# Kernel tuning notes

Measured on AMD Instinct MI355X. Metric: run time of the kernel, lower is better.

## Reference

```python
import jax, jax.numpy as jnp
from jax import lax
import numpy as np


D_MODEL = 1024
BATCH = 4
SEQ = 4096
DEPTH = 4

D_MIX = D_MODEL
D_CONV = D_MIX // 4
D_CONF = D_MIX // 4
D_DN = D_MIX // 2
DN_HEADS = 4
DN_HEAD_DIM = D_DN // DN_HEADS
SHORT_CONV_W = 3
CONF_CONV_W = 31
DN_CONV_W = 4
DN_CHUNK = 64
D_FF = ((8 * D_MODEL + 3 * 256 - 1) // (3 * 256)) * 256
IN_COLS = 3 * D_CONV + 2 * D_CONF + 4 * D_DN + 2 * DN_HEADS
N_MOD = 6
EPS = 1e-6


def rmsnorm(x, g):
    xf = x.astype(jnp.float32)
    y = xf * lax.rsqrt(jnp.mean(xf * xf, axis=-1, keepdims=True) + EPS)
    return y.astype(x.dtype) * g


def layernorm(x, g, b):
    xf = x.astype(jnp.float32)
    mu = jnp.mean(xf, axis=-1, keepdims=True)
    var = jnp.mean(jnp.square(xf - mu), axis=-1, keepdims=True)
    return ((xf - mu) * lax.rsqrt(var + 1e-5)).astype(x.dtype) * g + b


def causal_dwconv(x, w):
    K, C = w.shape
    xp = jnp.pad(x, ((0, 0), (K - 1, 0), (0, 0)))
    return lax.conv_general_dilated(xp, w[:, None, :].astype(x.dtype), window_strides=(1,), padding='VALID',
                                    dimension_numbers=('NWC', 'WIO', 'NWC'), feature_group_count=C)


def l2norm(x):
    return x * lax.rsqrt(jnp.sum(x * x, axis=-1, keepdims=True) + EPS)


def chunk_gated_delta_rule(q, k, v, g, beta):
    Bsz, T, H, Dk = q.shape
    C = DN_CHUNK
    N = T // C
    def to_chunks(t):
        return t.reshape(Bsz, N, C, H, -1).transpose(0, 3, 1, 2, 4)
    q = to_chunks(q) * (Dk ** -0.5)
    k = to_chunks(k)
    v = to_chunks(v)
    beta = beta.reshape(Bsz, N, C, H).transpose(0, 3, 1, 2)
    g = jnp.cumsum(g.reshape(Bsz, N, C, H).transpose(0, 3, 1, 2), axis=-1)
    causal = jnp.tril(jnp.ones((C, C), dtype=bool))
    strict = jnp.tril(jnp.ones((C, C), dtype=bool), -1)
    diff = g[..., :, None] - g[..., None, :]
    decay = jnp.where(causal, jnp.exp(jnp.where(causal, diff, 0.0)), 0.0)
    k_beta = k * beta[..., None]
    v_beta = v * beta[..., None]
    Lm = jnp.where(strict, jnp.einsum('bhncd,bhnsd->bhncs', k_beta, k) * decay, 0.0)
    eye = jnp.eye(C, dtype=q.dtype)
    Tm = lax.linalg.triangular_solve(eye + Lm, jnp.broadcast_to(eye, Lm.shape), left_side=True,
                                     lower=True, unit_diagonal=True)
    u = jnp.einsum('bhncs,bhnse->bhnce', Tm, v_beta)
    w = jnp.einsum('bhncs,bhnsd->bhncd', Tm, k_beta * jnp.exp(g)[..., None])
    qk = jnp.where(causal, jnp.einsum('bhncd,bhnsd->bhncs', q, k) * decay, 0.0)

    def step(S, inp):
        q_i, k_i, u_i, w_i, g_i, qk_i = inp
        v_new = u_i - jnp.einsum('bhcd,bhde->bhce', w_i, S)
        o = (jnp.einsum('bhcd,bhde->bhce', q_i * jnp.exp(g_i)[..., None], S)
             + jnp.einsum('bhcs,bhse->bhce', qk_i, v_new))
        g_last = g_i[..., -1]
        S = (S * jnp.exp(g_last)[..., None, None]
             + jnp.einsum('bhcd,bhce->bhde', k_i * jnp.exp(g_last[..., None] - g_i)[..., None], v_new))
        return S, o

    xs = tuple(jnp.moveaxis(t, 2, 0) for t in (q, k, u, w, g, qk))
    S0 = jnp.zeros((Bsz, H, Dk, v.shape[-1]), jnp.float32)
    _, o = lax.scan(step, S0, xs)
    return o.transpose(1, 0, 3, 2, 4).reshape(Bsz, T, H, -1)


def setup_inputs(seed: int = 0) -> dict:
    key = jax.random.key(seed)
    ks = jax.random.split(key, 24)
    f32 = jnp.float32
    def nrm(k, shape, scale):
        return jax.random.normal(k, shape, f32) * scale
    L, D = DEPTH, D_MODEL
    dt = jax.random.uniform(ks[13], (L, DN_HEADS), f32, minval=1e-3, maxval=0.1)
    return {
        'x': nrm(ks[0], (BATCH, SEQ, D), 1.0),
        'c': nrm(ks[1], (BATCH, D), 1.0),
        'w_ada': nrm(ks[2], (L, D, N_MOD * D), 0.5 * D ** -0.5),
        'b_ada': nrm(ks[3], (L, N_MOD * D), 0.02),
        'norm_mix_g': 1.0 + nrm(ks[4], (L, D), 0.02),
        'norm_ffn_g': 1.0 + nrm(ks[5], (L, D), 0.02),
        'w_in': nrm(ks[6], (L, D, IN_COLS), D ** -0.5),
        'conv_a_w': nrm(ks[7], (L, SHORT_CONV_W, D_CONV), SHORT_CONV_W ** -0.5),
        'conf_dw_w': nrm(ks[8], (L, CONF_CONV_W, D_CONF), CONF_CONV_W ** -0.5),
        'conf_dw_b': nrm(ks[9], (L, D_CONF), 0.02),
        'conf_ln_g': 1.0 + nrm(ks[10], (L, D_CONF), 0.02),
        'conf_ln_b': nrm(ks[11], (L, D_CONF), 0.02),
        'dn_conv_w': nrm(ks[12], (L, DN_CONV_W, 3 * D_DN), DN_CONV_W ** -0.5),
        'dn_a_log': jnp.log(jax.random.uniform(ks[14], (L, DN_HEADS), f32, minval=1.0, maxval=16.0)),
        'dn_dt_bias': dt + jnp.log(-jnp.expm1(-dt)),
        'dn_norm_g': 1.0 + nrm(ks[15], (L, DN_HEAD_DIM), 0.02),
        'w_out': nrm(ks[16], (L, D_MIX, D), D_MIX ** -0.5),
        'w_ffn_in': nrm(ks[17], (L, D, 2 * D_FF), D ** -0.5),
        'w_ffn_out': nrm(ks[18], (L, D_FF, D), D_FF ** -0.5),
        'final_norm_g': 1.0 + nrm(ks[19], (D,), 0.02),
    }


def reference(x, c, w_ada, b_ada, norm_mix_g, norm_ffn_g, w_in, conv_a_w, conf_dw_w, conf_dw_b,
              conf_ln_g, conf_ln_b, dn_conv_w, dn_a_log, dn_dt_bias, dn_norm_g, w_out,
              w_ffn_in, w_ffn_out, final_norm_g):
    Bsz, T, _ = x.shape
    c_act = jax.nn.silu(c)
    sizes = [D_CONV] * 3 + [D_CONF] * 2 + [D_DN] * 4 + [DN_HEADS] * 2
    split_idx = np.cumsum(sizes)[:-1].tolist()
    for l in range(DEPTH):
        mod = (c_act @ w_ada[l] + b_ada[l])[:, None, :]
        sh1, sc1, g1, sh2, sc2, g2 = jnp.split(mod, N_MOD, axis=-1)

        h = rmsnorm(x, norm_mix_g[l]) * (1.0 + sc1) + sh1
        proj = h @ w_in[l]
        (a_b, a_c, a_v, b_a, b_g, c_q, c_k, c_v, c_z, c_alpha, c_beta) = jnp.split(proj, split_idx, axis=-1)

        y_a = a_b * causal_dwconv(a_c * a_v, conv_a_w[l])

        u = b_a * jax.nn.sigmoid(b_g)
        u = causal_dwconv(u, conf_dw_w[l]) + conf_dw_b[l]
        y_b = jax.nn.silu(layernorm(u, conf_ln_g[l], conf_ln_b[l]))

        qkv = jax.nn.silu(causal_dwconv(jnp.concatenate([c_q, c_k, c_v], axis=-1), dn_conv_w[l]))
        q, k, v = jnp.split(qkv.astype(jnp.float32), 3, axis=-1)
        q = l2norm(q.reshape(Bsz, T, DN_HEADS, DN_HEAD_DIM))
        k = l2norm(k.reshape(Bsz, T, DN_HEADS, DN_HEAD_DIM))
        v = v.reshape(Bsz, T, DN_HEADS, DN_HEAD_DIM)
        gdec = -jnp.exp(dn_a_log[l].astype(jnp.float32)) * jax.nn.softplus(
            c_alpha.astype(jnp.float32) + dn_dt_bias[l].astype(jnp.float32))
        beta = jax.nn.sigmoid(c_beta.astype(jnp.float32))
        o = chunk_gated_delta_rule(q, k, v, gdec, beta).astype(x.dtype)
        z = c_z.reshape(Bsz, T, DN_HEADS, DN_HEAD_DIM)
        y_c = (rmsnorm(o, dn_norm_g[l]) * jax.nn.silu(z)).reshape(Bsz, T, D_DN)

        mix = jnp.concatenate([y_a, y_b, y_c], axis=-1) @ w_out[l]
        x = x + g1 * mix

        h = rmsnorm(x, norm_ffn_g[l]) * (1.0 + sc2) + sh2
        gate, up = jnp.split(h @ w_ffn_in[l], 2, axis=-1)
        x = x + g2 * ((jax.nn.silu(gate) * up) @ w_ffn_out[l])
    return rmsnorm(x, final_norm_g)
```

## Files before the change

### kernel.hip

```cpp
#include <hip/hip_runtime.h>
#include <hip/hip_cooperative_groups.h>
#include <cstdio>
namespace cg = cooperative_groups;

#ifndef ONE_LAUNCH
#define ONE_LAUNCH 1
#endif
#ifndef REPEAT_MASK
#define REPEAT_MASK 0
#endif

#define LAS __attribute__((address_space(3)))
typedef unsigned short bf16_t;
typedef short bf16x8 __attribute__((ext_vector_type(8)));
typedef float f32x4 __attribute__((ext_vector_type(4)));
typedef float f32x2 __attribute__((ext_vector_type(2)));
typedef unsigned u32x4 __attribute__((ext_vector_type(4)));
typedef unsigned u32x2 __attribute__((ext_vector_type(2)));
typedef __bf16 nbf16x2 __attribute__((ext_vector_type(2)));

constexpr int MTOK = 16384, DM = 1024, NL = 4, NB = 4, SEQ = 4096;
constexpr int NIN = 3336, NINP = 3584, DFF = 2816, NF1 = 2 * DFF, NMOD = 6 * DM;
constexpr int LDS_BYTES = 131072 + 64 + 6144, LDS_BAR_OFF = 131072, LDS_CW_OFF = 131072 + 64;
constexpr int NPH = 2 + 7 * NL;

constexpr size_t SZ_WIN = (size_t)NL * NINP * DM * 2, SZ_WOUT = (size_t)NL * DM * DM * 2, SZ_WF1 = (size_t)NL * NF1 * DM * 2, SZ_WF2 = (size_t)NL * DM * DFF * 2;
constexpr size_t WS_WIN = 0, WS_WOUT = WS_WIN + SZ_WIN, WS_WF1 = WS_WOUT + SZ_WOUT, WS_WF2 = WS_WF1 + SZ_WF1;
constexpr size_t WS_MOD = WS_WF2 + SZ_WF2;
constexpr size_t WS_ALAST = WS_MOD + (size_t)NL * NB * NMOD * 4;
constexpr size_t WS_H = WS_ALAST + 4096;
constexpr size_t WS_YCAT = WS_H + (size_t)MTOK * DM * 2;
constexpr size_t WS_PROJ = WS_YCAT + (size_t)MTOK * DM * 2;
constexpr int ITEM_BYTES = 90112, OFF_W = 0, OFF_Q = 16384, OFF_KT = 32768, OFF_QK = 49152, OFF_U = 57344;
constexpr size_t WS_DELTA = WS_PROJ + (size_t)MTOK * NINP * 2;
constexpr size_t WS_BAR = WS_DELTA + (size_t)1024 * ITEM_BYTES;
constexpr size_t WS_END = WS_BAR + 16384;

struct P {
    const float *x, *c, *w_ada, *b_ada, *norm_mix_g, *norm_ffn_g, *w_in, *conv_a_w, *conf_dw_w, *conf_dw_b, *conf_ln_g, *conf_ln_b,
        *dn_conv_w, *dn_a_log, *dn_dt_bias, *dn_norm_g, *w_out, *w_ffn_in, *w_ffn_out, *final_norm_g;
    float* out; unsigned char* ws; int ph_lo, ph_hi;
};

__device__ __forceinline__ float bf2f(bf16_t v) { return __uint_as_float(((unsigned)v) << 16); }
__device__ __forceinline__ unsigned pk2(float a, float b) { f32x2 v = {a, b}; nbf16x2 r = __builtin_convertvector(v, nbf16x2); return __builtin_bit_cast(unsigned, r); }
__device__ __forceinline__ bf16_t f2bf(float a) { return (bf16_t)(pk2(a, 0.f) & 0xffffu); }
__device__ __forceinline__ float lo16(unsigned w) { return __uint_as_float(w << 16); }
__device__ __forceinline__ float hi16(unsigned w) { return __uint_as_float(w & 0xffff0000u); }
__device__ __forceinline__ float sigmoid_f(float v) { return __builtin_amdgcn_rcpf(1.f + __expf(-v)); }
__device__ __forceinline__ float silu_f(float v) { return v * sigmoid_f(v); }
__device__ __forceinline__ float wave_sum(float v) {
#pragma unroll
    for (int o = 32; o; o >>= 1) v += __shfl_xor(v, o);
    return v;
}
__device__ __forceinline__ void unpack8(const u32x4 w, float (&f)[8]) {
    f[0] = lo16(w.x); f[1] = hi16(w.x); f[2] = lo16(w.y); f[3] = hi16(w.y); f[4] = lo16(w.z); f[5] = hi16(w.z); f[6] = lo16(w.w); f[7] = hi16(w.w);
}
__device__ __forceinline__ u32x4 pack8(const float (&f)[8]) { u32x4 w; w.x = pk2(f[0], f[1]); w.y = pk2(f[2], f[3]); w.z = pk2(f[4], f[5]); w.w = pk2(f[6], f[7]); return w; }
#define MFMA16(a, b, c) __builtin_amdgcn_mfma_f32_16x16x32_bf16((a), (b), (c), 0, 0, 0)

namespace pg8 {
constexpr int BM = 256, BK = 64, HALF = 128, HTB = HALF * BK * 2, STAGE_BYTES = 8 * HTB, NXCD = 8, WGM = 8;
__host__ __device__ __forceinline__ int lds_byte(int r, int c) { const int st = (r >> 4) * 2 + (c >> 5), rr = r & 15, cc = c & 31, ob = rr * 64 + cc * 2; return st * 1024 + (ob ^ (((ob >> 9) & 1) << 5)); }
__host__ __device__ __forceinline__ void stage_rc(int b, int& R, int& C) { const int st = b / 1024, sb = b % 1024, swz = sb ^ (((sb >> 9) & 1) << 5); R = (st >> 1) * 16 + swz / 64; C = (st & 1) * 32 + (swz % 64) / 2; }
__host__ __device__ __forceinline__ int perm32(int rho) { const int n = rho >> 4, i = rho & 15; return 8 * (i >> 2) + 4 * n + (i & 3); }
struct Unit { int pm, pn; };
struct Gemm { const bf16_t* A; const bf16_t* Bt; int M, N, K; };
struct StaticOrder {
    int nM, nN, nwg, G, c;
    __device__ void init(int M, int N, int G_, int c_) { nM = M / BM; nN = N / BM; nwg = nM * nN; G = G_; c = c_; }
    __device__ bool next(int i, Unit& u) const {
        const long L = (long)i * G + c; if (L >= nwg) return false;
        int wgid = (int)L; { const int q = nwg / NXCD, r = nwg % NXCD, xcd = wgid % NXCD, off = wgid / NXCD; wgid = (xcd < r ? xcd * (q + 1) : r * (q + 1) + (xcd - r) * q) + off; }
        const int nig = WGM * nN, gid = wgid / nig, fm = gid * WGM, gsz = (nM - fm) < WGM ? (nM - fm) : WGM;
        u.pm = fm + ((wgid % nig) % gsz); u.pn = (wgid % nig) / gsz; return true;
    }
// ... 220 lines not shown
    }
}

__device__ __forceinline__ void phase_norm(const int tidx, const float* xin, const float* g, const float* modl, int shoff, int scoff, bf16_t* hout) {
    const int wave = tidx >> 6, lane = tidx & 63;
    for (int row0 = (blockIdx.x * 8 + wave) * 2; row0 < MTOK; row0 += gridDim.x * 16) {
        const int b = row0 >> 12;
        f32x4 v[2][4], gg[4], sc[4], sh[4];
#pragma unroll
        for (int rr = 0; rr < 2; ++rr)
#pragma unroll
            for (int i = 0; i < 4; ++i) v[rr][i] = *(const f32x4*)(xin + (size_t)(row0 + rr) * DM + i * 256 + lane * 4);
#pragma unroll
        for (int i = 0; i < 4; ++i) { const int k = i * 256 + lane * 4;
            gg[i] = *(const f32x4*)(g + k); sc[i] = *(const f32x4*)(modl + (size_t)b * NMOD + scoff + k); sh[i] = *(const f32x4*)(modl + (size_t)b * NMOD + shoff + k); }
#pragma unroll
        for (int rr = 0; rr < 2; ++rr) {
            float ss = 0.f;
#pragma unroll
            for (int i = 0; i < 4; ++i) ss += v[rr][i][0] * v[rr][i][0] + v[rr][i][1] * v[rr][i][1] + v[rr][i][2] * v[rr][i][2] + v[rr][i][3] * v[rr][i][3];
            ss = wave_sum(ss);
            const float rinv = rsqrtf(ss * (1.f / DM) + 1e-6f);
#pragma unroll
            for (int i = 0; i < 4; ++i) { const int k = i * 256 + lane * 4;
                const f32x4 y = v[rr][i] * rinv * gg[i] * (sc[i] + 1.f) + sh[i];
                u32x2 w; w.x = pk2(y[0], y[1]); w.y = pk2(y[2], y[3]);
                *(u32x2*)(hout + (size_t)(row0 + rr) * DM + k) = w; }
        }
    }
}
__device__ __forceinline__ void phase_final(const int tidx, float* x, const float* g) {
    const int wave = tidx >> 6, lane = tidx & 63;
    for (int row0 = (blockIdx.x * 8 + wave) * 2; row0 < MTOK; row0 += gridDim.x * 16) {
        f32x4 v[2][4], gg[4];
#pragma unroll
        for (int rr = 0; rr < 2; ++rr)
#pragma unroll
            for (int i = 0; i < 4; ++i) v[rr][i] = *(const f32x4*)(x + (size_t)(row0 + rr) * DM + i * 256 + lane * 4);
#pragma unroll
        for (int i = 0; i < 4; ++i) gg[i] = *(const f32x4*)(g + i * 256 + lane * 4);
#pragma unroll
        for (int rr = 0; rr < 2; ++rr) {
            float ss = 0.f;
#pragma unroll
            for (int i = 0; i < 4; ++i) ss += v[rr][i][0] * v[rr][i][0] + v[rr][i][1] * v[rr][i][1] + v[rr][i][2] * v[rr][i][2] + v[rr][i][3] * v[rr][i][3];
            ss = wave_sum(ss);
            const float rinv = rsqrtf(ss * (1.f / DM) + 1e-6f);
#pragma unroll
            for (int i = 0; i < 4; ++i) *(f32x4*)(x + (size_t)(row0 + rr) * DM + i * 256 + lane * 4) = v[rr][i] * rinv * gg[i];
        }
    }
}


__device__ __forceinline__ void norm_panel(const int tidx, const float* xin, const float* g, const float* modl, int shoff, int scoff, bf16_t* hout, int rbeg, int nrows) {
    const int wave = tidx >> 6, lane = tidx & 63;
    const int b = rbeg >> 12;
    f32x4 gg[4], sc[4], sh[4];
#pragma unroll
    for (int i = 0; i < 4; ++i) { const int k = i * 256 + lane * 4;
        gg[i] = *(const f32x4*)(g + k); sc[i] = *(const f32x4*)(modl + (size_t)b * NMOD + scoff + k); sh[i] = *(const f32x4*)(modl + (size_t)b * NMOD + shoff + k); }
    for (int row0 = rbeg + wave * 2; row0 < rbeg + nrows; row0 += 16) {
        f32x4 v[2][4];
#pragma unroll
        for (int rr = 0; rr < 2; ++rr)
#pragma unroll
            for (int i = 0; i < 4; ++i) v[rr][i] = *(const f32x4*)(xin + (size_t)(row0 + rr) * DM + i * 256 + lane * 4);
#pragma unroll
        for (int rr = 0; rr < 2; ++rr) {
            float ss = 0.f;
#pragma unroll
            for (int i = 0; i < 4; ++i) ss += v[rr][i][0] * v[rr][i][0] + v[rr][i][1] * v[rr][i][1] + v[rr][i][2] * v[rr][i][2] + v[rr][i][3] * v[rr][i][3];
            ss = wave_sum(ss);
            const float rinv = rsqrtf(ss * (1.f / DM) + 1e-6f);
#pragma unroll
            for (int i = 0; i < 4; ++i) { const int k = i * 256 + lane * 4;
                const f32x4 y = v[rr][i] * rinv * gg[i] * (sc[i] + 1.f) + sh[i];
                u32x2 w; w.x = pk2(y[0], y[1]); w.y = pk2(y[2], y[3]);
                *(u32x2*)(hout + (size_t)(row0 + rr) * DM + k) = w; }
        }
    }
}
__device__ __forceinline__ void final_panel(const int tidx, float* x, const float* g, int rbeg, int nrows) {
    const int wave = tidx >> 6, lane = tidx & 63;
    f32x4 gg[4];
#pragma unroll
    for (int i = 0; i < 4; ++i) gg[i] = *(const f32x4*)(g + i * 256 + lane * 4);
    for (int row0 = rbeg + wave * 2; row0 < rbeg + nrows; row0 += 16) {
        f32x4 v[2][4];
#pragma unroll
        for (int rr = 0; rr < 2; ++rr)
#pragma unroll
            for (int i = 0; i < 4; ++i) v[rr][i] = *(const f32x4*)(x + (size_t)(row0 + rr) * DM + i * 256 + lane * 4);
#pragma unroll
        for (int rr = 0; rr < 2; ++rr) {
            float ss = 0.f;
#pragma unroll
            for (int i = 0; i < 4; ++i) ss += v[rr][i][0] * v[rr][i][0] + v[rr][i][1] * v[rr][i][1] + v[rr][i][2] * v[rr][i][2] + v[rr][i][3] * v[rr][i][3];
            ss = wave_sum(ss);
            const float rinv = rsqrtf(ss * (1.f / DM) + 1e-6f);
#pragma unroll
            for (int i = 0; i < 4; ++i) *(f32x4*)(x + (size_t)(row0 + rr) * DM + i * 256 + lane * 4) = v[rr][i] * rinv * gg[i];
        }
    }
}
__device__ __forceinline__ void panel_post(const int tidx, unsigned* cnt0, const pg8::StaticOrder& S) {
    asm volatile("s_waitcnt vmcnt(0)" ::: "memory");
    __syncthreads();
    if (tidx == 0) {
        __builtin_amdgcn_fence(__ATOMIC_RELEASE, "agent");
        asm volatile("s_waitcnt vmcnt(0)" ::: "memory");
        pg8::Unit u;
        for (int i = 0; S.next(i, u); ++i) (void)__hip_atomic_fetch_add(cnt0 + u.pm, 1u, __ATOMIC_RELAXED, __HIP_MEMORY_SCOPE_AGENT);
    }
}
__device__ __forceinline__ void panel_wait(const int tidx, unsigned* cnt) {
    if (tidx == 0) {
        unsigned sp = 0;
        while (__hip_atomic_load(cnt, __ATOMIC_RELAXED, __HIP_MEMORY_SCOPE_AGENT) < 4u) { __builtin_amdgcn_s_sleep(1); if (++sp > (1u << 22)) break; }
        __builtin_amdgcn_fence(__ATOMIC_ACQUIRE, "agent");
        asm volatile("s_waitcnt vmcnt(0)" ::: "memory");
    }
    __syncthreads();
}

__device__ __forceinline__ void phase_dprep(const int tidx, const P& p, int l, LAS unsigned char* L) {
    LAS bf16_t* Qn = (LAS bf16_t*)(L + 0);
    LAS bf16_t* Kn = (LAS bf16_t*)(L + 17408);
    LAS bf16_t* KbgT = (LAS bf16_t*)(L + 34816);
    LAS bf16_t* KtlT = (LAS bf16_t*)(L + 53248);
    LAS bf16_t* VbT = (LAS bf16_t*)(L + 71680);
    LAS float* Lm = (LAS float*)(L + 90112);
    LAS bf16_t* Tm = (LAS bf16_t*)(L + 107520);
    LAS bf16_t* QKm = (LAS bf16_t*)(L + 116736);
    LAS float* gcs = (LAS float*)(L + 125952);
    LAS float* betas = gcs + 64;
    LAS float* cwl = (LAS float*)(L + LDS_CW_OFF);
    const bf16_t* proj = (const bf16_t*)(p.ws + WS_PROJ);
    float* alast = (float*)(p.ws + WS_ALAST);
    for (int item = blockIdx.x; item < 1024; item += gridDim.x) {
        __syncthreads();
        int tid = tidx; asm volatile("" : "+v"(tid));
        const int lane = tid & 63, wave = tid >> 6, r = lane & 15, q = lane >> 4;
        const int h = item & 3, n = (item >> 2) & 63, b = item >> 8;
        const int t0 = b * SEQ + n * 64;
        unsigned char* itp = p.ws + WS_DELTA + (size_t)item * ITEM_BYTES;
        const int run = (tid >> 4) & 15, d0 = (tid & 15) * 8, tk0 = run * 4, whichA = tid >> 8;
        u32x4 rawA[7], rawB[7];
#pragma unroll
        for (int rr = 0; rr < 7; ++rr) {
            const int pos = n * 64 + tk0 - 3 + rr;
            rawA[rr] = (u32x4){0u, 0u, 0u, 0u}; rawB[rr] = (u32x4){0u, 0u, 0u, 0u};
            if (pos >= 0) { const bf16_t* pr = proj + (size_t)(t0 + tk0 - 3 + rr) * NINP + 1280 + h * 128 + d0;
                rawA[rr] = *(const u32x4*)(pr + whichA * 512);
                if (tid < 256) rawB[rr] = *(const u32x4*)(pr + 1024); }
        }
        if (tid < 384) {
#pragma unroll
            for (int j = 0; j < 4; ++j) cwl[j * 384 + tid] = p.dn_conv_w[(size_t)(l * 4 + j) * 1536 + (tid >> 7) * 512 + h * 128 + (tid & 127)];
        }
        if (wave == 7) {
            const bf16_t* pr = proj + (size_t)(t0 + lane) * NINP;
            const float alpha = bf2f(pr[3328 + h]), braw = bf2f(pr[3332 + h]);
            const float xx = alpha + p.dn_dt_bias[l * 4 + h];
            const float sp = fmaxf(xx, 0.f) + log1pf(__expf(-fabsf(xx)));
            float gc = -__expf(p.dn_a_log[l * 4 + h]) * sp;
#pragma unroll
            for (int o = 1; o < 64; o <<= 1) { const float tv = __shfl_up(gc, o); if (lane >= o) gc += tv; }
            gcs[lane] = gc; betas[lane] = sigmoid_f(braw);
        }
        __syncthreads();
        const float gl = gcs[63];
#pragma unroll
        for (int pass = 0; pass < 2; ++pass) {
            if (pass == 1 && tid >= 256) break;
            const int which = pass ? 2 : whichA;
            const LAS float* cw = cwl + which * 128 + d0;
            float y[4][8];
#pragma unroll
            for (int i = 0; i < 4; ++i)
#pragma unroll
                for (int d = 0; d < 8; ++d) y[i][d] = 0.f;
#pragma unroll
            for (int j = 0; j < 4; ++j) {
                const f32x4 w0 = *(const LAS f32x4*)(cw + j * 384), w1 = *(const LAS f32x4*)(cw + j * 384 + 4);
#pragma unroll
                for (int i = 0; i < 4; ++i) { float rf[8]; unpack8(pass ? rawB[i + j] : rawA[i + j], rf);
#pragma unroll
                    for (int d = 0; d < 4; ++d) { y[i][d] += w0[d] * rf[d]; y[i][4 + d] += w1[d] * rf[4 + d]; } }
            }
// ... 6 lines not shown
#pragma unroll
                    for (int d = 0; d < 8; ++d) ss += y[i][d] * y[i][d];
                    ss += __shfl_xor(ss, 1); ss += __shfl_xor(ss, 2); ss += __shfl_xor(ss, 4); ss += __shfl_xor(ss, 8);
                    float rinv = rsqrtf(ss + 1e-6f);
                    if (which == 0) rinv *= 0.08838834764831845f;
#pragma unroll
                    for (int d = 0; d < 8; ++d) y[i][d] *= rinv;
                }
            }
            if (which == 0) {
#pragma unroll
                for (int i = 0; i < 4; ++i) *(LAS u32x4*)(Qn + (tk0 + i) * 136 + d0) = pack8(y[i]);
            } else if (which == 1) {
                float f1[4], f2[4];
#pragma unroll
                for (int i = 0; i < 4; ++i) { const float gc = gcs[tk0 + i]; f1[i] = betas[tk0 + i] * __expf(gc); f2[i] = __expf(gl - gc); }
#pragma unroll
                for (int i = 0; i < 4; ++i) *(LAS u32x4*)(Kn + (tk0 + i) * 136 + d0) = pack8(y[i]);
#pragma unroll
                for (int d = 0; d < 8; ++d) {
                    u32x2 a, c; a.x = pk2(y[0][d] * f1[0], y[1][d] * f1[1]); a.y = pk2(y[2][d] * f1[2], y[3][d] * f1[3]); c.x = pk2(y[0][d] * f2[0], y[1][d] * f2[1]); c.y = pk2(y[2][d] * f2[2], y[3][d] * f2[3]);
                    *(LAS u32x2*)(KbgT + (d0 + d) * 72 + tk0) = a; *(LAS u32x2*)(KtlT + (d0 + d) * 72 + tk0) = c; }
            } else {
                float bt[4];
#pragma unroll
                for (int i = 0; i < 4; ++i) bt[i] = betas[tk0 + i];
#pragma unroll
                for (int d = 0; d < 8; ++d) { u32x2 a; a.x = pk2(y[0][d] * bt[0], y[1][d] * bt[1]); a.y = pk2(y[2][d] * bt[2], y[3][d] * bt[3]);
                    *(LAS u32x2*)(VbT + (d0 + d) * 72 + tk0) = a; }
            }
        }
        __syncthreads();
        {
            const int mat = wave >> 2, cb = wave & 3;
            LAS bf16_t* Asrc = mat ? Qn : Kn;
            bf16x8 a[4];
#pragma unroll
            for (int kb = 0; kb < 4; ++kb) a[kb] = *(LAS bf16x8*)(Asrc + (16 * cb + r) * 136 + 32 * kb + 8 * q);
#pragma unroll
            for (int sb = 0; sb < 4; ++sb) {
                f32x4 acc = {0.f, 0.f, 0.f, 0.f};
                if (sb <= cb) {
#pragma unroll
                    for (int kb = 0; kb < 4; ++kb) { const bf16x8 bb = *(LAS bf16x8*)(Kn + (16 * sb + r) * 136 + 32 * kb + 8 * q); acc = MFMA16(a[kb], bb, acc); }
                }
                const int s = 16 * sb + r; const float gs = gcs[s];
#pragma unroll
                for (int j = 0; j < 4; ++j) { const int c = 16 * cb + 4 * q + j; const float dec = __expf(gcs[c] - gs);
                    if (mat == 0) Lm[c * 68 + s] = (s < c) ? acc[j] * betas[c] * dec : 0.f;
                    else QKm[c * 72 + s] = f2bf((s <= c) ? acc[j] * dec : 0.f); }
            }
        }
        __syncthreads();
        if (wave == 0) {
            float t[64];
            int zoff; asm volatile("v_mov_b32 %0, 0" : "=v"(zoff));
            LAS float* Lz = Lm + zoff;
            f32x4 rowbuf[2][16];
            t[0] = (lane == 0) ? 1.f : 0.f;
            rowbuf[1][0] = *(LAS f32x4*)(Lz + 1 * 68);
#pragma unroll
            for (int i = 1; i < 64; ++i) {
                if (i + 1 < 64) {
#pragma unroll
                    for (int j4 = 0; j4 < (i + 4) / 4; ++j4) rowbuf[(i + 1) & 1][j4] = *(LAS f32x4*)(Lz + (i + 1) * 68 + 4 * j4);
                }
                __builtin_amdgcn_sched_barrier(0);
                float acc0 = (i == lane) ? 1.f : 0.f, acc1 = 0.f;
#pragma unroll
                for (int j = 0; j < i; ++j) { if (j & 1) acc1 -= rowbuf[i & 1][j >> 2][j & 3] * t[j]; else acc0 -= rowbuf[i & 1][j >> 2][j & 3] * t[j]; }
                t[i] = acc0 + acc1;
                __builtin_amdgcn_sched_barrier(0);
            }
#pragma unroll
            for (int i = 0; i < 64; ++i) Tm[i * 72 + lane] = f2bf(t[i]);
            if (lane == 0) alast[item] = __expf(gl);
        } else {
            for (int jb = wave - 1; jb < 40; jb += 7) {
                if (jb < 16) {
                    const int tb = jb >> 2, kb = jb & 3, tok = 16 * tb + r;
                    const u32x2 lo = *(LAS u32x2*)(Qn + tok * 136 + 32 * kb + 4 * q), hi = *(LAS u32x2*)(Qn + tok * 136 + 32 * kb + 16 + 4 * q);
                    const float e = __expf(gcs[tok]);
                    u32x4 w; w.x = pk2(lo16(lo.x) * e, hi16(lo.x) * e); w.y = pk2(lo16(lo.y) * e, hi16(lo.y) * e); w.z = pk2(lo16(hi.x) * e, hi16(hi.x) * e); w.w = pk2(lo16(hi.y) * e, hi16(hi.y) * e);
                    *(u32x4*)(itp + OFF_Q + (size_t)(jb * 64 + lane) * 16) = w;
                } else if (jb < 32) {
                    const int f = jb - 16, db = f >> 1, kb = f & 1, dk = 16 * db + r;
                    const u32x2 lo = *(LAS u32x2*)(KtlT + dk * 72 + 32 * kb + 4 * q), hi = *(LAS u32x2*)(KtlT + dk * 72 + 32 * kb + 16 + 4 * q);
                    u32x4 w; w.x = lo.x; w.y = lo.y; w.z = hi.x; w.w = hi.y;
                    *(u32x4*)(itp + OFF_KT + (size_t)(f * 64 + lane) * 16) = w;
                } else {
                    const int f = jb - 32, tb = f >> 1, kb = f & 1, tok = 16 * tb + r;
                    const u32x2 lo = *(LAS u32x2*)(QKm + tok * 72 + 32 * kb + 4 * q), hi = *(LAS u32x2*)(QKm + tok * 72 + 32 * kb + 16 + 4 * q);
                    u32x4 w; w.x = lo.x; w.y = lo.y; w.z = hi.x; w.w = hi.y;
                    *(u32x4*)(itp + OFF_QK + (size_t)(f * 64 + lane) * 16) = w;
                }
            }
        }
        __syncthreads();
        {
            const int s = wave;
            bf16x8 vb[2];
#pragma unroll
            for (int kb = 0; kb < 2; ++kb) vb[kb] = *(LAS bf16x8*)(VbT + (16 * s + r) * 72 + 32 * kb + 8 * q);
#pragma unroll
            for (int tb = 0; tb < 4; ++tb) {
                f32x4 acc = {0.f, 0.f, 0.f, 0.f};
#pragma unroll
                for (int kb = 0; kb < 2; ++kb) { const bf16x8 a = *(LAS bf16x8*)(Tm + (16 * tb + r) * 72 + 32 * kb + 8 * q); acc = MFMA16(a, vb[kb], acc); }
                *(f32x4*)(itp + OFF_U + (size_t)((s * 4 + tb) * 64 + lane) * 16) = acc;
            }
            const int kbp = wave & 3, tbh = wave >> 2;
            bf16x8 ka[2][2];
#pragma unroll
            for (int d = 0; d < 2; ++d)
#pragma unroll
                for (int kb = 0; kb < 2; ++kb) ka[d][kb] = *(LAS bf16x8*)(KbgT + (16 * (2 * kbp + d) + r) * 72 + 32 * kb + 8 * q);
#pragma unroll
            for (int tt = 0; tt < 2; ++tt) {
                const int tb = 2 * tbh + tt;
                f32x4 a0 = {0.f, 0.f, 0.f, 0.f}, a1 = {0.f, 0.f, 0.f, 0.f};
#pragma unroll
                for (int kb = 0; kb < 2; ++kb) { const bf16x8 tf = *(LAS bf16x8*)(Tm + (16 * tb + r) * 72 + 32 * kb + 8 * q); a0 = MFMA16(ka[0][kb], tf, a0); a1 = MFMA16(ka[1][kb], tf, a1); }
                u32x4 w; w.x = pk2(a0[0], a0[1]); w.y = pk2(a0[2], a0[3]); w.z = pk2(a1[0], a1[1]); w.w = pk2(a1[2], a1[3]);
                *(u32x4*)(itp + OFF_W + (size_t)((tb * 4 + kbp) * 64 + lane) * 16) = w;
            }
        }
    }
}

__device__ __forceinline__ void mixer_a(const int tidx, const P& p, int l, int blk, int nblk) {
    const bf16_t* proj = (const bf16_t*)(p.ws + WS_PROJ); bf16_t* ycat = (bf16_t*)(p.ws + WS_YCAT);
    for (int unit = blk * 512 + tidx; unit < MTOK * 32; unit += nblk * 512) {
        const int t = unit >> 5, c0 = (unit & 31) * 8, pos = t & (SEQ - 1);
        float acc[8];
#pragma unroll
        for (int i = 0; i < 8; ++i) acc[i] = 0.f;
#pragma unroll
        for (int j = 0; j < 3; ++j) {
            if (pos - 2 + j >= 0) {
                const bf16_t* pr = proj + (size_t)(t - 2 + j) * NINP;
                float fc[8], fv[8]; unpack8(*(const u32x4*)(pr + 256 + c0), fc); unpack8(*(const u32x4*)(pr + 512 + c0), fv);
                const float* wp = p.conv_a_w + (size_t)(l * 3 + j) * 256 + c0;
                const f32x4 w0 = *(const f32x4*)wp, w1 = *(const f32x4*)(wp + 4);
#pragma unroll
                for (int i = 0; i < 4; ++i) { acc[i] += w0[i] * fc[i] * fv[i]; acc[4 + i] += w1[i] * fc[4 + i] * fv[4 + i]; }
            }
        }
        float fb[8]; unpack8(*(const u32x4*)(proj + (size_t)t * NINP + c0), fb);
#pragma unroll
        for (int i = 0; i < 8; ++i) acc[i] *= fb[i];
        *(u32x4*)(ycat + (size_t)t * DM + c0) = pack8(acc);
// ... 197 lines not shown
    unsigned sum, cnt, mine, sp = 0u;
    for (;;) {
        sum = 0u; cnt = 0u; mine = 0u;
#pragma unroll
        for (unsigned j = 0; j < 16; ++j) { const unsigned c = xb_ld(&bar[XB_XCNT(j)]); sum += c; cnt += (c > 0u) ? 1u : 0u; mine = (j == x) ? c : mine; }
        if (sum == G) break;
        __builtin_amdgcn_s_sleep(1);
        if ((++sp & 255u) == 0u) { if (xb_ld(&bar[XB_TMO])) break; if (sp > XB_SPIN_CAP) { atomicAdd(&bar[XB_TMO], 1u); break; } }
    }
    nloc = mine > 0u ? mine : 1u; nx = cnt > 0u ? cnt : 1u;
}
__device__ __forceinline__ void xcd_barrier(const XcdBarrier& b) {
    asm volatile("s_waitcnt vmcnt(0)" ::: "memory");
    __syncthreads();
    if (threadIdx.x == 0) {
        unsigned* bar = b.bar;
        __builtin_amdgcn_s_waitcnt(0);
        unsigned nloc = b.st[0], nx = b.st[1];
        if (nloc == 0u) { xcd_barrier_complete(bar, b.x, nloc, nx); b.st[0] = nloc; b.st[1] = nx; }
        const unsigned old = xb_add(&bar[XB_XSUB(b.x)], 1u);
        const unsigned gen = old / nloc;
        if (old + 1u == (gen + 1u) * nloc) {
            __builtin_amdgcn_fence(__ATOMIC_RELEASE, "agent");
            asm volatile("s_waitcnt vmcnt(0)" ::: "memory");
            const unsigned og = xb_add(&bar[XB_TOP], 1u);
            const unsigned tg = og / nx;
            if (og + 1u == (tg + 1u) * nx) xb_add(&bar[XB_TOPGEN], 1u);
            else XB_SPIN(xb_ld(&bar[XB_TOPGEN]) == tg, bar);
            __builtin_amdgcn_fence(__ATOMIC_ACQUIRE, "agent");
            xb_add(&bar[XB_XGEN(b.x)], 1u);
            asm volatile("s_waitcnt vmcnt(0)" ::: "memory");
        } else {
            XB_SPIN(xb_ld(&bar[XB_XGEN(b.x)]) == gen, bar);
            __builtin_amdgcn_fence(__ATOMIC_ACQUIRE, "agent");
            asm volatile("s_waitcnt vmcnt(0)" ::: "memory");
        }
    }
    __syncthreads();
}

template <int KIND>
__device__ __forceinline__ void run_kind(const int tidx, const P& p, int l, LAS unsigned char* L) {
    const float* modl = (const float*)(p.ws + WS_MOD) + (size_t)l * NB * NMOD;
    bf16_t* hbuf = (bf16_t*)(p.ws + WS_H); bf16_t* ycat = (bf16_t*)(p.ws + WS_YCAT); bf16_t* proj = (bf16_t*)(p.ws + WS_PROJ);
    const float* xin = (l == 0) ? p.x : p.out;
    if constexpr (KIND == 0) phase_prep(tidx, p, L);
    if constexpr (KIND == 1) phase_norm(tidx, xin, p.norm_mix_g + l * DM, modl, 0, DM, hbuf);
    if constexpr (KIND == 2) { pg8::Gemm g{hbuf, (const bf16_t*)(p.ws + WS_WIN) + (size_t)l * NINP * DM, MTOK, NINP, DM}; pg8::StaticOrder S; S.init(MTOK, NINP, gridDim.x, blockIdx.x);
        pg8::EpiProj E{proj, NINP}; pg8::gemm_phase<pg8::EpiProj>(tidx, L, g, S, E); }
    if constexpr (KIND == 3) phase_dprep(tidx, p, l, L);
    if constexpr (KIND == 4) phase_scan(tidx, p, l, L);
    if constexpr (KIND == 5) phase_onorm(tidx, p, l);
    if constexpr (KIND == 6) { pg8::Gemm g{ycat, (const bf16_t*)(p.ws + WS_WOUT) + (size_t)l * DM * DM, MTOK, DM, DM}; pg8::StaticOrder S; S.init(MTOK, DM, gridDim.x, blockIdx.x);
        pg8::EpiResid E{xin, p.out, modl + 2 * DM}; pg8::gemm_phase<pg8::EpiResid>(tidx, L, g, S, E);
        unsigned* cnt = (unsigned*)(p.ws + WS_BAR) + XCD_BAR_WORDS + (l * 2 + 0) * 64; pg8::Unit u;
        panel_post(tidx, cnt, S);
        for (int i = 0; S.next(i, u); ++i) {
            panel_wait(tidx, cnt + u.pm); norm_panel(tidx, p.out, p.norm_ffn_g + l * DM, modl, 3 * DM, 4 * DM, hbuf, u.pm * 256 + u.pn * 64, 64); } }
    if constexpr (KIND == 7) phase_norm(tidx, p.out, p.norm_ffn_g + l * DM, modl, 3 * DM, 4 * DM, hbuf);
    if constexpr (KIND == 8) { pg8::Gemm g{hbuf, (const bf16_t*)(p.ws + WS_WF1) + (size_t)l * NF1 * DM, MTOK, NF1, DM}; pg8::StaticOrder S; S.init(MTOK, NF1, gridDim.x, blockIdx.x);
        pg8::EpiSwiGLU E{proj}; pg8::gemm_phase<pg8::EpiSwiGLU>(tidx, L, g, S, E); }
    if constexpr (KIND == 9) { pg8::Gemm g{proj, (const bf16_t*)(p.ws + WS_WF2) + (size_t)l * DM * DFF, MTOK, DM, DFF}; pg8::StaticOrder S; S.init(MTOK, DM, gridDim.x, blockIdx.x);
        pg8::EpiResid E{p.out, p.out, modl + 5 * DM}; pg8::gemm_phase<pg8::EpiResid>(tidx, L, g, S, E);
        unsigned* cnt = (unsigned*)(p.ws + WS_BAR) + XCD_BAR_WORDS + (l * 2 + 1) * 64; pg8::Unit u;
        panel_post(tidx, cnt, S);
        for (int i = 0; S.next(i, u); ++i) {
            panel_wait(tidx, cnt + u.pm);
            if (l + 1 < NL) norm_panel(tidx, p.out, p.norm_mix_g + (l + 1) * DM, modl + (size_t)NB * NMOD, 0, DM, hbuf, u.pm * 256 + u.pn * 64, 64);
            else final_panel(tidx, p.out, p.final_norm_g, u.pm * 256 + u.pn * 64, 64);
        } }
    if constexpr (KIND == 10) phase_final(tidx, p.out, p.final_norm_g);
}
__host__ __device__ inline void phase_decode(int ph, int& kind, int& l) {
    if (ph == 0) { kind = 0; l = 0; } else if (ph == 1) { kind = 1; l = 0; }
    else { const int sp = (ph - 2) % 7; l = (ph - 2) / 7; kind = (sp < 5) ? 2 + sp : 3 + sp; }
}

#if ONE_LAUNCH
__global__ void __launch_bounds__(512, 2) hymba_fwd(P p) {
    extern __shared__ __attribute__((aligned(16))) unsigned char lds_raw[];
    LAS unsigned char* L = (LAS unsigned char*)lds_raw;
    cg::grid_group grid = cg::this_grid();
    if (threadIdx.x < 16) ((LAS unsigned*)(L + LDS_BAR_OFF))[threadIdx.x] = 0u;
    __syncthreads();
    const XcdBarrier bar = xcd_barrier_post((unsigned*)(p.ws + WS_BAR), (volatile LAS unsigned*)(L + LDS_BAR_OFF));
    for (int ph = p.ph_lo; ph < p.ph_hi; ++ph) {
        if (ph == p.ph_lo + 1) grid.sync();
        else if (ph > p.ph_lo + 1) xcd_barrier(bar);
        int kind, l; phase_decode(ph, kind, l);
        int tidx = threadIdx.x; asm volatile("" : "+v"(tidx));
#if REPEAT_MASK
        if ((REPEAT_MASK >> kind) & 1) {
            switch (kind) { case 1: run_kind<1>(tidx, p, l, L); break; case 2: run_kind<2>(tidx, p, l, L); break; case 3: run_kind<3>(tidx, p, l, L); break; case 4: run_kind<4>(tidx, p, l, L); break;
                case 5: run_kind<5>(tidx, p, l, L); break; case 7: run_kind<7>(tidx, p, l, L); break; case 8: run_kind<8>(tidx, p, l, L); break; default: break; }
            __syncthreads();
        }
#endif
        switch (kind) {
        case 0: run_kind<0>(tidx, p, l, L); break; case 1: run_kind<1>(tidx, p, l, L); break; case 2: run_kind<2>(tidx, p, l, L); break; case 3: run_kind<3>(tidx, p, l, L); break;
        case 4: run_kind<4>(tidx, p, l, L); break; case 5: run_kind<5>(tidx, p, l, L); break; case 6: run_kind<6>(tidx, p, l, L); break; case 7: run_kind<7>(tidx, p, l, L); break;
        case 8: run_kind<8>(tidx, p, l, L); break; case 9: run_kind<9>(tidx, p, l, L); break; default: run_kind<10>(tidx, p, l, L); break;
        }
    }
}
#define LAUNCH_FN(kind) ((const void*)hymba_fwd)
#else
template <int KIND> __global__ void __launch_bounds__(512, 2) hymba_ph(P p) {
    extern __shared__ __attribute__((aligned(16))) unsigned char lds_raw[];
    run_kind<KIND>((int)threadIdx.x, p, p.ph_hi, (LAS unsigned char*)lds_raw);
}
static const void* ph_fn(int kind) {
    switch (kind) { case 0: return (const void*)hymba_ph<0>; case 1: return (const void*)hymba_ph<1>; case 2: return (const void*)hymba_ph<2>; case 3: return (const void*)hymba_ph<3>;
        case 4: return (const void*)hymba_ph<4>; case 5: return (const void*)hymba_ph<5>; case 6: return (const void*)hymba_ph<6>; case 7: return (const void*)hymba_ph<7>;
        case 8: return (const void*)hymba_ph<8>; case 9: return (const void*)hymba_ph<9>; default: return (const void*)hymba_ph<10>; }
}
#define LAUNCH_FN(kind) ph_fn(kind)
#endif

extern "C" void kernel_launch(void* const* d_in, const int* in_sizes, int n_in, void* d_out, int out_size, void* d_ws, size_t ws_size, hipStream_t stream) {
    static int grid = 0;
    if (grid == 0) {
        if (n_in != 20 || out_size != MTOK * DM || ws_size < WS_END) { fprintf(stderr, "kernel_launch: unexpected problem (n_in %d out %d ws %zu need %zu)\n", n_in, out_size, ws_size, (size_t)WS_END); grid = -1; return; }
        int dev = 0, cus = 0, per_cu = 0;
        (void)hipGetDevice(&dev); (void)hipDeviceGetAttribute(&cus, hipDeviceAttributeMultiprocessorCount, dev);
        for (int k = 0; k <= 10; ++k)
            if (hipFuncSetAttribute(LAUNCH_FN(k), hipFuncAttributeMaxDynamicSharedMemorySize, LDS_BYTES) != hipSuccess) { fprintf(stderr, "kernel_launch: hipFuncSetAttribute failed\n"); grid = -1; return; }
#if ONE_LAUNCH
        if (hipOccupancyMaxActiveBlocksPerMultiprocessor(&per_cu, (const void*)hymba_fwd, 512, LDS_BYTES) != hipSuccess || per_cu < 1) { fprintf(stderr, "kernel_launch: occupancy query failed (%d)\n", per_cu); (void)hipGetLastError(); per_cu = 1; }
#else
        per_cu = 1;
#endif
        grid = cus * per_cu;
        if (grid < SCAN_BLOCKS + 32) { fprintf(stderr, "kernel_launch: grid %d too small\n", grid); grid = -1; return; }
    }
    if (grid < 0) return;
    P p{};
    const float** pp = (const float**)&p;
    for (int i = 0; i < 20; ++i) pp[i] = (const float*)d_in[i];
    p.out = (float*)d_out; p.ws = (unsigned char*)d_ws;
#if ONE_LAUNCH
    p.ph_lo = 0; p.ph_hi = NPH;
    if (hipMemsetAsync((unsigned char*)d_ws + WS_BAR, 0, 16384, stream) != hipSuccess) { fprintf(stderr, "kernel_launch: memset of the barrier words failed\n"); return; }
    void* args[] = {&p};
    hipError_t e = hipLaunchCooperativeKernel((const void*)hymba_fwd, dim3(grid), dim3(512), args, LDS_BYTES, stream);
    if (e != hipSuccess) fprintf(stderr, "cooperative launch failed: %s (grid %d)\n", hipGetErrorString(e), grid);
#else
    if (hipMemsetAsync((unsigned char*)d_ws + WS_BAR, 0, 16384, stream) != hipSuccess) return;
    for (int ph = 0; ph < NPH; ++ph) { int kind, l; phase_decode(ph, kind, l); p.ph_lo = kind; p.ph_hi = l; void* args[] = {&p};
        (void)hipLaunchKernel(ph_fn(kind), dim3(grid), dim3(512), args, LDS_BYTES, stream); }
#endif
}
```

Baseline: 2.896 ms.

## Blocked triangular inverse in delta prep and unfuse panel norms into phases

```diff
diff --git a/kernel.hip b/kernel.hip
--- a/kernel.hip
+++ b/kernel.hip
@@ -21,8 +21,8 @@
 
 constexpr int MTOK = 16384, DM = 1024, NL = 4, NB = 4, SEQ = 4096;
 constexpr int NIN = 3336, NINP = 3584, DFF = 2816, NF1 = 2 * DFF, NMOD = 6 * DM;
-constexpr int LDS_BYTES = 131072 + 64 + 6144, LDS_BAR_OFF = 131072, LDS_CW_OFF = 131072 + 64;
-constexpr int NPH = 2 + 7 * NL;
+constexpr int LDS_BYTES = 131072 + 64 + 6144 + 17408, LDS_BAR_OFF = 131072, LDS_CW_OFF = 131072 + 64, LDS_TF_OFF = LDS_CW_OFF + 6144;
+constexpr int NPH = 1 + 9 * NL + 1;
 
 constexpr size_t SZ_WIN = (size_t)NL * NINP * DM * 2, SZ_WOUT = (size_t)NL * DM * DM * 2, SZ_WF1 = (size_t)NL * NF1 * DM * 2, SZ_WF2 = (size_t)NL * DM * DFF * 2;
 constexpr size_t WS_WIN = 0, WS_WOUT = WS_WIN + SZ_WIN, WS_WF1 = WS_WOUT + SZ_WOUT, WS_WF2 = WS_WF1 + SZ_WF1;
@@ -349,78 +349,6 @@
     }
 }
 
-
-__device__ __forceinline__ void norm_panel(const int tidx, const float* xin, const float* g, const float* modl, int shoff, int scoff, bf16_t* hout, int rbeg, int nrows) {
-    const int wave = tidx >> 6, lane = tidx & 63;
-    const int b = rbeg >> 12;
-    f32x4 gg[4], sc[4], sh[4];
-#pragma unroll
-    for (int i = 0; i < 4; ++i) { const int k = i * 256 + lane * 4;
-        gg[i] = *(const f32x4*)(g + k); sc[i] = *(const f32x4*)(modl + (size_t)b * NMOD + scoff + k); sh[i] = *(const f32x4*)(modl + (size_t)b * NMOD + shoff + k); }
-    for (int row0 = rbeg + wave * 2; row0 < rbeg + nrows; row0 += 16) {
-        f32x4 v[2][4];
-#pragma unroll
-        for (int rr = 0; rr < 2; ++rr)
-#pragma unroll
-            for (int i = 0; i < 4; ++i) v[rr][i] = *(const f32x4*)(xin + (size_t)(row0 + rr) * DM + i * 256 + lane * 4);
-#pragma unroll
-        for (int rr = 0; rr < 2; ++rr) {
-            float ss = 0.f;
-#pragma unroll
-            for (int i = 0; i < 4; ++i) ss += v[rr][i][0] * v[rr][i][0] + v[rr][i][1] * v[rr][i][1] + v[rr][i][2] * v[rr][i][2] + v[rr][i][3] * v[rr][i][3];
-            ss = wave_sum(ss);
-            const float rinv = rsqrtf(ss * (1.f / DM) + 1e-6f);
-#pragma unroll
-            for (int i = 0; i < 4; ++i) { const int k = i * 256 + lane * 4;
-                const f32x4 y = v[rr][i] * rinv * gg[i] * (sc[i] + 1.f) + sh[i];
-                u32x2 w; w.x = pk2(y[0], y[1]); w.y = pk2(y[2], y[3]);
-                *(u32x2*)(hout + (size_t)(row0 + rr) * DM + k) = w; }
-        }
-    }
-}
-__device__ __forceinline__ void final_panel(const int tidx, float* x, const float* g, int rbeg, int nrows) {
-    const int wave = tidx >> 6, lane = tidx & 63;
-    f32x4 gg[4];
-#pragma unroll
-    for (int i = 0; i < 4; ++i) gg[i] = *(const f32x4*)(g + i * 256 + lane * 4);
-    for (int row0 = rbeg + wave * 2; row0 < rbeg + nrows; row0 += 16) {
-        f32x4 v[2][4];
-#pragma unroll
-        for (int rr = 0; rr < 2; ++rr)
-#pragma unroll
-            for (int i = 0; i < 4; ++i) v[rr][i] = *(const f32x4*)(x + (size_t)(row0 + rr) * DM + i * 256 + lane * 4);
-#pragma unroll
-        for (int rr = 0; rr < 2; ++rr) {
-            float ss = 0.f;
-#pragma unroll
-            for (int i = 0; i < 4; ++i) ss += v[rr][i][0] * v[rr][i][0] + v[rr][i][1] * v[rr][i][1] + v[rr][i][2] * v[rr][i][2] + v[rr][i][3] * v[rr][i][3];
-            ss = wave_sum(ss);
-            const float rinv = rsqrtf(ss * (1.f / DM) + 1e-6f);
-#pragma unroll
-            for (int i = 0; i < 4; ++i) *(f32x4*)(x + (size_t)(row0 + rr) * DM + i * 256 + lane * 4) = v[rr][i] * rinv * gg[i];
-        }
-    }
-}
-__device__ __forceinline__ void panel_post(const int tidx, unsigned* cnt0, const pg8::StaticOrder& S) {
-    asm volatile("s_waitcnt vmcnt(0)" ::: "memory");
-    __syncthreads();
-    if (tidx == 0) {
-        __builtin_amdgcn_fence(__ATOMIC_RELEASE, "agent");
-        asm volatile("s_waitcnt vmcnt(0)" ::: "memory");
-        pg8::Unit u;
-        for (int i = 0; S.next(i, u); ++i) (void)__hip_atomic_fetch_add(cnt0 + u.pm, 1u, __ATOMIC_RELAXED, __HIP_MEMORY_SCOPE_AGENT);
-    }
-}
-__device__ __forceinline__ void panel_wait(const int tidx, unsigned* cnt) {
-    if (tidx == 0) {
-        unsigned sp = 0;
-        while (__hip_atomic_load(cnt, __ATOMIC_RELAXED, __HIP_MEMORY_SCOPE_AGENT) < 4u) { __builtin_amdgcn_s_sleep(1); if (++sp > (1u << 22)) break; }
-        __builtin_amdgcn_fence(__ATOMIC_ACQUIRE, "agent");
-        asm volatile("s_waitcnt vmcnt(0)" ::: "memory");
-    }
-    __syncthreads();
-}
-
 __device__ __forceinline__ void phase_dprep(const int tidx, const P& p, int l, LAS unsigned char* L) {
     LAS bf16_t* Qn = (LAS bf16_t*)(L + 0);
     LAS bf16_t* Kn = (LAS bf16_t*)(L + 17408);
@@ -433,6 +361,7 @@
     LAS float* gcs = (LAS float*)(L + 125952);
     LAS float* betas = gcs + 64;
     LAS float* cwl = (LAS float*)(L + LDS_CW_OFF);
+    LAS float* Tf = (LAS float*)(L + LDS_TF_OFF);
     const bf16_t* proj = (const bf16_t*)(p.ws + WS_PROJ);
     float* alast = (float*)(p.ws + WS_ALAST);
     for (int item = blockIdx.x; item < 1024; item += gridDim.x) {
@@ -545,31 +474,38 @@
             }
         }
         __syncthreads();
-        if (wave == 0) {
-            float t[64];
+        if (wave < 4) {
+            const int blk = wave, c = lane & 15;
             int zoff; asm volatile("v_mov_b32 %0, 0" : "=v"(zoff));
-            LAS float* Lz = Lm + zoff;
-            f32x4 rowbuf[2][16];
-            t[0] = (lane == 0) ? 1.f : 0.f;
-            rowbuf[1][0] = *(LAS f32x4*)(Lz + 1 * 68);
-#pragma unroll
-            for (int i = 1; i < 64; ++i) {
-                if (i + 1 < 64) {
-#pragma unroll
-                    for (int j4 = 0; j4 < (i + 4) / 4; ++j4) rowbuf[(i + 1) & 1][j4] = *(LAS f32x4*)(Lz + (i + 1) * 68 + 4 * j4);
+            LAS float* Lb = Lm + (16 * blk) * 68 + 16 * blk + zoff;
+            float t[16];
+            f32x4 rb[2][4];
+            t[0] = (c == 0) ? 1.f : 0.f;
+            rb[1][0] = *(LAS f32x4*)(Lb + 1 * 68);
+#pragma unroll
+            for (int i = 1; i < 16; ++i) {
+                if (i + 1 < 16) {
+#pragma unroll
+                    for (int j4 = 0; j4 < (i + 4) / 4; ++j4) rb[(i + 1) & 1][j4] = *(LAS f32x4*)(Lb + (i + 1) * 68 + 4 * j4);
                 }
                 __builtin_amdgcn_sched_barrier(0);
-                float acc0 = (i == lane) ? 1.f : 0.f, acc1 = 0.f;
-#pragma unroll
-                for (int j = 0; j < i; ++j) { if (j & 1) acc1 -= rowbuf[i & 1][j >> 2][j & 3] * t[j]; else acc0 -= rowbuf[i & 1][j >> 2][j & 3] * t[j]; }
+                float acc0 = (i == c) ? 1.f : 0.f, acc1 = 0.f;
+#pragma unroll
+                for (int j = 0; j < i; ++j) { if (j & 1) acc1 -= rb[i & 1][j >> 2][j & 3] * t[j]; else acc0 -= rb[i & 1][j >> 2][j & 3] * t[j]; }
                 t[i] = acc0 + acc1;
                 __builtin_amdgcn_sched_barrier(0);
             }
-#pragma unroll
-            for (int i = 0; i < 64; ++i) Tm[i * 72 + lane] = f2bf(t[i]);
-            if (lane == 0) alast[item] = __expf(gl);
+            if (q == 0) {
+#pragma unroll
+                for (int i = 0; i < 16; ++i) { Tf[(16 * blk + i) * 68 + 16 * blk + c] = t[i]; Tm[(16 * blk + i) * 72 + 16 * blk + c] = f2bf(t[i]); }
+            }
+            for (int cb = blk + 1; cb < 4; ++cb) {
+#pragma unroll
+                for (int jj = 0; jj < 4; ++jj) Tm[(16 * blk + 4 * q + jj) * 72 + 16 * cb + r] = (bf16_t)0;
+            }
         } else {
-            for (int jb = wave - 1; jb < 40; jb += 7) {
+            if (wave == 4 && lane == 0) alast[item] = __expf(gl);
+            for (int jb = wave - 4; jb < 40; jb += 4) {
                 if (jb < 16) {
                     const int tb = jb >> 2, kb = jb & 3, tok = 16 * tb + r;
                     const u32x2 lo = *(LAS u32x2*)(Qn + tok * 136 + 32 * kb + 4 * q), hi = *(LAS u32x2*)(Qn + tok * 136 + 32 * kb + 16 + 4 * q);
@@ -590,6 +526,24 @@
             }
         }
         __syncthreads();
+#pragma unroll
+        for (int d = 1; d < 4; ++d) {
+            if (wave < 4 - d) {
+                const int bj = wave, bi = wave + d;
+                f32x4 M = {0.f, 0.f, 0.f, 0.f};
+#pragma unroll
+                for (int kk = 0; kk < d; ++kk) { const int bk = bj + kk;
+#pragma unroll
+                    for (int s = 0; s < 4; ++s) M = __builtin_amdgcn_mfma_f32_16x16x4f32(Lm[(16 * bi + r) * 68 + 16 * bk + 4 * s + q], Tf[(16 * bk + 4 * s + q) * 68 + 16 * bj + r], M, 0, 0, 0);
+                }
+                f32x4 Tn = {0.f, 0.f, 0.f, 0.f};
+#pragma unroll
+                for (int s = 0; s < 4; ++s) Tn = __builtin_amdgcn_mfma_f32_16x16x4f32(Tf[(16 * bi + r) * 68 + 16 * bi + 4 * q + s], M[s], Tn, 0, 0, 0);
+#pragma unroll
+                for (int jj = 0; jj < 4; ++jj) { Tf[(16 * bi + 4 * q + jj) * 68 + 16 * bj + r] = -Tn[jj]; Tm[(16 * bi + 4 * q + jj) * 72 + 16 * bj + r] = f2bf(-Tn[jj]); }
+            }
+            __syncthreads();
+        }
         {
             const int s = wave;
             bf16x8 vb[2];
@@ -893,28 +847,16 @@
     if constexpr (KIND == 4) phase_scan(tidx, p, l, L);
     if constexpr (KIND == 5) phase_onorm(tidx, p, l);
     if constexpr (KIND == 6) { pg8::Gemm g{ycat, (const bf16_t*)(p.ws + WS_WOUT) + (size_t)l * DM * DM, MTOK, DM, DM}; pg8::StaticOrder S; S.init(MTOK, DM, gridDim.x, blockIdx.x);
-        pg8::EpiResid E{xin, p.out, modl + 2 * DM}; pg8::gemm_phase<pg8::EpiResid>(tidx, L, g, S, E);
-        unsigned* cnt = (unsigned*)(p.ws + WS_BAR) + XCD_BAR_WORDS + (l * 2 + 0) * 64; pg8::Unit u;
-        panel_post(tidx, cnt, S);
-        for (int i = 0; S.next(i, u); ++i) {
-            panel_wait(tidx, cnt + u.pm); norm_panel(tidx, p.out, p.norm_ffn_g + l * DM, modl, 3 * DM, 4 * DM, hbuf, u.pm * 256 + u.pn * 64, 64); } }
+        pg8::EpiResid E{xin, p.out, modl + 2 * DM}; pg8::gemm_phase<pg8::EpiResid>(tidx, L, g, S, E); }
     if constexpr (KIND == 7) phase_norm(tidx, p.out, p.norm_ffn_g + l * DM, modl, 3 * DM, 4 * DM, hbuf);
     if constexpr (KIND == 8) { pg8::Gemm g{hbuf, (const bf16_t*)(p.ws + WS_WF1) + (size_t)l * NF1 * DM, MTOK, NF1, DM}; pg8::StaticOrder S; S.init(MTOK, NF1, gridDim.x, blockIdx.x);
         pg8::EpiSwiGLU E{proj}; pg8::gemm_phase<pg8::EpiSwiGLU>(tidx, L, g, S, E); }
     if constexpr (KIND == 9) { pg8::Gemm g{proj, (const bf16_t*)(p.ws + WS_WF2) + (size_t)l * DM * DFF, MTOK, DM, DFF}; pg8::StaticOrder S; S.init(MTOK, DM, gridDim.x, blockIdx.x);
-        pg8::EpiResid E{p.out, p.out, modl + 5 * DM}; pg8::gemm_phase<pg8::EpiResid>(tidx, L, g, S, E);
-        unsigned* cnt = (unsigned*)(p.ws + WS_BAR) + XCD_BAR_WORDS + (l * 2 + 1) * 64; pg8::Unit u;
-        panel_post(tidx, cnt, S);
-        for (int i = 0; S.next(i, u); ++i) {
-            panel_wait(tidx, cnt + u.pm);
-            if (l + 1 < NL) norm_panel(tidx, p.out, p.norm_mix_g + (l + 1) * DM, modl + (size_t)NB * NMOD, 0, DM, hbuf, u.pm * 256 + u.pn * 64, 64);
-            else final_panel(tidx, p.out, p.final_norm_g, u.pm * 256 + u.pn * 64, 64);
-        } }
+        pg8::EpiResid E{p.out, p.out, modl + 5 * DM}; pg8::gemm_phase<pg8::EpiResid>(tidx, L, g, S, E); }
     if constexpr (KIND == 10) phase_final(tidx, p.out, p.final_norm_g);
 }
 __host__ __device__ inline void phase_decode(int ph, int& kind, int& l) {
-    if (ph == 0) { kind = 0; l = 0; } else if (ph == 1) { kind = 1; l = 0; }
-    else { const int sp = (ph - 2) % 7; l = (ph - 2) / 7; kind = (sp < 5) ? 2 + sp : 3 + sp; }
+    if (ph == 0) { kind = 0; l = 0; } else if (ph == NPH - 1) { kind = 10; l = 0; } else { l = (ph - 1) / 9; kind = 1 + (ph - 1) % 9; }
 }
 
 #if ONE_LAUNCH
@@ -986,7 +928,6 @@
     hipError_t e = hipLaunchCooperativeKernel((const void*)hymba_fwd, dim3(grid), dim3(512), args, LDS_BYTES, stream);
     if (e != hipSuccess) fprintf(stderr, "cooperative launch failed: %s (grid %d)\n", hipGetErrorString(e), grid);
 #else
-    if (hipMemsetAsync((unsigned char*)d_ws + WS_BAR, 0, 16384, stream) != hipSuccess) return;
     for (int ph = 0; ph < NPH; ++ph) { int kind, l; phase_decode(ph, kind, l); p.ph_lo = kind; p.ph_hi = l; void* args[] = {&p};
         (void)hipLaunchKernel(ph_fn(kind), dim3(grid), dim3(512), args, LDS_BYTES, stream); }
 #endif
```

Measured after the change: 2.795 ms. -3.5%, faster.
